# Kernel tuning notes

Measured on AMD Instinct MI355X. Metric: run time of the kernel, lower is better.

## Reference

```python
import math
import jax, jax.numpy as jnp
from jax import lax

D_MODEL = 2048
BATCH = 8
SEQ = 4096
DEPTH = 1
DEC_BATCH = 8
DEC_SEQ = 16
PAST_LEN = 1024

CHUNK = 64
SSM_WIDTH = D_MODEL // 2
SSM_GROUP = 16
SSM_GROUPS = SSM_WIDTH // SSM_GROUP
SSM_STATE = 64
HEAD_DIM = 64
N_HEADS = (D_MODEL // 2) // HEAD_DIM
N_KV_HEADS = max(1, N_HEADS // 8)
GQA_GROUP = N_HEADS // N_KV_HEADS
ATTN_WIDTH = N_HEADS * HEAD_DIM
KV_WIDTH = N_KV_HEADS * HEAD_DIM
WINDOW = 128
BAND_CHUNKS = -(-WINDOW // CHUNK)
SCALE = HEAD_DIM ** -0.5
N_BUCKETS = 32
MAX_DISTANCE = 128
EPS = 1e-6
IN_WIDTH = 2 * SSM_WIDTH + 2 * ATTN_WIDTH + 2 * KV_WIDTH + 2 * D_MODEL
SPLITS = (SSM_WIDTH,
          2 * SSM_WIDTH,
          2 * SSM_WIDTH + ATTN_WIDTH,
          2 * SSM_WIDTH + ATTN_WIDTH + KV_WIDTH,
          2 * SSM_WIDTH + ATTN_WIDTH + 2 * KV_WIDTH,
          2 * SSM_WIDTH + 2 * ATTN_WIDTH + 2 * KV_WIDTH,
          2 * SSM_WIDTH + 2 * ATTN_WIDTH + 2 * KV_WIDTH + D_MODEL)


def _rmsnorm(x, g):
    xf = x.astype(jnp.float32)
    y = xf * lax.rsqrt(jnp.mean(xf * xf, axis=-1, keepdims=True) + EPS) * g.astype(jnp.float32)
    return y.astype(x.dtype)


def _t5_bucket(rel):
    half = N_BUCKETS // 2
    n = -rel
    ret = jnp.where(n < 0, half, 0)
    n = jnp.abs(n)
    max_exact = half // 2
    nf = jnp.maximum(n, 1).astype(jnp.float32)
    large = max_exact + (jnp.log(nf / max_exact) / math.log(MAX_DISTANCE / max_exact)
                         * (half - max_exact)).astype(jnp.int32)
    large = jnp.minimum(large, half - 1)
    return ret + jnp.where(n < max_exact, n, large)


def _rel_bias(rel, table):
    b = table.astype(jnp.float32)[_t5_bucket(rel)]
    b = jnp.moveaxis(b, -1, 0)
    return b.reshape(N_KV_HEADS, GQA_GROUP, rel.shape[0], rel.shape[1])


def _sink_softmax(s, sinks):
    sk = sinks.astype(jnp.float32).reshape(N_KV_HEADS, GQA_GROUP, 1, 1)
    m = jnp.maximum(jnp.max(s, axis=-1, keepdims=True), sk)
    e = jnp.exp(s - m)
    return e / (jnp.sum(e, axis=-1, keepdims=True) + jnp.exp(sk - m))


def _mixer_inputs(x, norm_gain, w_in, q_gain, k_gain):
    B, L = x.shape[0], x.shape[1]
    h = _rmsnorm(x, norm_gain) @ w_in
    u, z_a, q, k, v, z_b, g_a, g_b = jnp.split(h, SPLITS, axis=-1)
    q = _rmsnorm(q.reshape(B, L, N_HEADS, HEAD_DIM), q_gain)
    k = _rmsnorm(k.reshape(B, L, N_KV_HEADS, HEAD_DIM), k_gain)
    v = v.reshape(B, L, N_KV_HEADS, HEAD_DIM)
    return u, z_a, q, k, v, z_b, g_a, g_b


def _discretize(a_re, a_im, log_dt, b_re, b_im):
    a_re = a_re.astype(jnp.float32)
    a_im = a_im.astype(jnp.float32)
    b_re = b_re.astype(jnp.float32)
    b_im = b_im.astype(jnp.float32)
    dt = jnp.exp(log_dt.astype(jnp.float32))[:, None]
    mag = jnp.exp(a_re * dt)
    ang = a_im * dt
    lam_re = mag * jnp.cos(ang)
    lam_im = mag * jnp.sin(ang)
    den = a_re * a_re + a_im * a_im
    cr = ((lam_re - 1.0) * a_re + lam_im * a_im) / den
    ci = (lam_im * a_re - (lam_re - 1.0) * a_im) / den
    bb_re = cr[..., None] * b_re - ci[..., None] * b_im
    bb_im = cr[..., None] * b_im + ci[..., None] * b_re
    return lam_re, lam_im, bb_re, bb_im


def _combine(e1, e2):
    a1r, a1i, b1r, b1i = e1
    a2r, a2i, b2r, b2i = e2
    return (a2r * a1r - a2i * a1i,
            a2r * a1i + a2i * a1r,
            a2r * b1r - a2i * b1i + b2r,
            a2r * b1i + a2i * b1r + b2i)


def _s5(u, h0_re, h0_im, lam_re, lam_im, bb_re, bb_im, c_re, c_im, d_skip):
    B, L = u.shape[0], u.shape[1]
    uf = u.astype(jnp.float32).reshape(B, L, SSM_GROUPS, SSM_GROUP)
    bu_re = jnp.einsum('blgc,gpc->blgp', uf, bb_re)
    bu_im = jnp.einsum('blgc,gpc->blgp', uf, bb_im)
    a_re = jnp.broadcast_to(lam_re, (1, L, SSM_GROUPS, SSM_STATE))
    a_im = jnp.broadcast_to(lam_im, (1, L, SSM_GROUPS, SSM_STATE))
    acum_re, acum_im, h_re, h_im = lax.associative_scan(_combine, (a_re, a_im, bu_re, bu_im), axis=1)
    if h0_re is not None:
        h0r = h0_re.astype(jnp.float32)[:, None]
        h0i = h0_im.astype(jnp.float32)[:, None]
        h_re, h_im = (h_re + acum_re * h0r - acum_im * h0i,
                      h_im + acum_re * h0i + acum_im * h0r)
    y = (jnp.einsum('blgp,gcp->blgc', h_re, c_re.astype(jnp.float32))
         - jnp.einsum('blgp,gcp->blgc', h_im, c_im.astype(jnp.float32)))
    y = y.reshape(B, L, SSM_WIDTH) + d_skip.astype(jnp.float32) * u.astype(jnp.float32)
    return y.astype(u.dtype), h_re[:, -1], h_im[:, -1]


def _band_attention(q, k, v, rel_table, sinks):
    B, L = q.shape[0], q.shape[1]
    nc = L // CHUNK
    span = (BAND_CHUNKS + 1) * CHUNK
    qb = q.reshape(B, nc, CHUNK, N_KV_HEADS, GQA_GROUP, HEAD_DIM)

    def band(t):
        tc = t.reshape(B, nc, CHUNK, N_KV_HEADS, HEAD_DIM)
        tp = jnp.concatenate([jnp.zeros((B, BAND_CHUNKS) + tc.shape[2:], t.dtype), tc], axis=1)
        return jnp.concatenate([tp[:, j:j + nc] for j in range(BAND_CHUNKS + 1)], axis=2)

    kb, vb = band(k), band(v)
    s = jnp.einsum('bnqhgd,bnshd->bnhgqs', qb, kb).astype(jnp.float32) * SCALE
    q_off = jnp.arange(CHUNK)
    s_off = jnp.arange(span)
    rel = s_off[None, :] - BAND_CHUNKS * CHUNK - q_off[:, None]
    s = s + _rel_bias(rel, rel_table)
    key_chunk = jnp.arange(nc)[:, None] - BAND_CHUNKS + s_off[None, :] // CHUNK
    s = jnp.where((key_chunk >= 0)[None, :, None, None, None, :], s, -jnp.inf)
    p = _sink_softmax(s, sinks)
    o = jnp.einsum('bnhgqs,bnshd->bnqhgd', p.astype(vb.dtype), vb)
    return o.reshape(B, L, ATTN_WIDTH)


def _cached_attention(q, k, v, cache_k, cache_v, rel_table, sinks):
    Bd, T = q.shape[0], q.shape[1]
    R = cache_k.shape[1]
    kk = jnp.concatenate([cache_k.astype(k.dtype), k], axis=1)
    vv = jnp.concatenate([cache_v.astype(v.dtype), v], axis=1)
    qg = q.reshape(Bd, T, N_KV_HEADS, GQA_GROUP, HEAD_DIM)
    s = jnp.einsum('bqhgd,bshd->bhgqs', qg, kk).astype(jnp.float32) * SCALE
    rel = jnp.arange(R + T)[None, :] - R - jnp.arange(T)[:, None]
    s = s + _rel_bias(rel, rel_table)
    p = _sink_softmax(s, sinks)
    o = jnp.einsum('bhgqs,bshd->bqhgd', p.astype(vv.dtype), vv)
    return o.reshape(Bd, T, ATTN_WIDTH)


def _merge(x, y_ssm, z_a, o_attn, z_b, g_a, g_b, w_glu, b_glu, w_out_a, w_out_b, w_o):
    g = jax.nn.gelu(y_ssm, approximate=False)
    br_a = g * jax.nn.sigmoid(g @ w_glu + b_glu) * jax.nn.silu(z_a)
    br_b = o_attn * jax.nn.silu(z_b)
    mixed = jax.nn.sigmoid(g_a) * (br_a @ w_out_a) + jax.nn.sigmoid(g_b) * (br_b @ w_out_b)
    return x + mixed @ w_o


def setup_inputs(seed: int = 0) -> dict:
    key = jax.random.key(seed)
    ks = jax.random.split(key, 26)
    f32 = jnp.float32
    n = lambda k, s: jax.random.normal(k, s, f32)
    rows = min(WINDOW, PAST_LEN)
    return {
        "x_prompt": n(ks[0], (BATCH, SEQ, D_MODEL)),
        "x_sample": n(ks[1], (DEC_BATCH, DEC_SEQ, D_MODEL)),
        "cache_k": n(ks[2], (DEPTH, DEC_BATCH, rows, N_KV_HEADS, HEAD_DIM)),
        "cache_v": n(ks[3], (DEPTH, DEC_BATCH, rows, N_KV_HEADS, HEAD_DIM)),
        "state_ssm_re": 0.5 * n(ks[4], (DEPTH, DEC_BATCH, SSM_GROUPS, SSM_STATE)),
        "state_ssm_im": 0.5 * n(ks[5], (DEPTH, DEC_BATCH, SSM_GROUPS, SSM_STATE)),
        "norm_gain": 1.0 + 0.01 * n(ks[6], (DEPTH, D_MODEL)),
        "w_in": n(ks[7], (DEPTH, D_MODEL, IN_WIDTH)) * D_MODEL ** -0.5,
        "ssm_a_re": -0.5 + 0.01 * n(ks[8], (DEPTH, SSM_GROUPS, SSM_STATE)),
        "ssm_a_im": math.pi * jnp.arange(SSM_STATE, dtype=f32) + 0.01 * n(ks[9], (DEPTH, SSM_GROUPS, SSM_STATE)),
        "ssm_log_dt": jax.random.uniform(ks[10], (DEPTH, SSM_GROUPS), f32, math.log(1e-3), math.log(1e-1)),
        "ssm_b_re": n(ks[11], (DEPTH, SSM_GROUPS, SSM_STATE, SSM_GROUP)) * (2 * SSM_GROUP) ** -0.5,
        "ssm_b_im": n(ks[12], (DEPTH, SSM_GROUPS, SSM_STATE, SSM_GROUP)) * (2 * SSM_GROUP) ** -0.5,
        "ssm_c_re": n(ks[13], (DEPTH, SSM_GROUPS, SSM_GROUP, SSM_STATE)) * SSM_STATE ** -0.5,
        "ssm_c_im": n(ks[14], (DEPTH, SSM_GROUPS, SSM_GROUP, SSM_STATE)) * SSM_STATE ** -0.5,
        "ssm_d": n(ks[15], (DEPTH, SSM_WIDTH)),
        "w_glu": n(ks[16], (DEPTH, SSM_WIDTH, SSM_WIDTH)) * SSM_WIDTH ** -0.5,
        "b_glu": 0.01 * n(ks[17], (DEPTH, SSM_WIDTH)),
        "q_gain": 1.0 + 0.01 * n(ks[18], (DEPTH, HEAD_DIM)),
        "k_gain": 1.0 + 0.01 * n(ks[19], (DEPTH, HEAD_DIM)),
        "attn_sinks": n(ks[20], (DEPTH, N_HEADS)),
        "rel_bias": 0.5 * n(ks[21], (N_BUCKETS, N_HEADS)),
        "w_out_a": n(ks[22], (DEPTH, SSM_WIDTH, D_MODEL)) * SSM_WIDTH ** -0.5,
        "w_out_b": n(ks[23], (DEPTH, ATTN_WIDTH, D_MODEL)) * ATTN_WIDTH ** -0.5,
        "w_o": n(ks[24], (DEPTH, D_MODEL, D_MODEL)) * D_MODEL ** -0.5,
    }


def reference(x_prompt, x_sample, cache_k, cache_v, state_ssm_re, state_ssm_im,
              norm_gain, w_in, ssm_a_re, ssm_a_im, ssm_log_dt, ssm_b_re, ssm_b_im,
              ssm_c_re, ssm_c_im, ssm_d, w_glu, b_glu, q_gain, k_gain, attn_sinks,
              rel_bias, w_out_a, w_out_b, w_o):
    y_p, y_s = x_prompt, x_sample
    p_re, p_im, p_k, p_v = [], [], [], []
    s_re, s_im, s_k, s_v = [], [], [], []
# ... rest of the reference not shown
```

## Files before the change

### kernel.hip

```cpp
#include <hip/hip_runtime.h>
#include <hip/hip_cooperative_groups.h>
#include <cstdio>
#include <cstdint>
namespace cg = cooperative_groups;

#ifndef MK_N_LAUNCHES
#define MK_N_LAUNCHES 1
#endif

#define LAS __attribute__((address_space(3)))
typedef unsigned short bf16_t;
typedef short bf16x8 __attribute__((ext_vector_type(8)));
typedef short s16x4 __attribute__((ext_vector_type(4)));
typedef float f32x4 __attribute__((ext_vector_type(4)));
typedef float f32x2 __attribute__((ext_vector_type(2)));
typedef float f32x16 __attribute__((ext_vector_type(16)));
typedef unsigned u32x4 __attribute__((ext_vector_type(4)));
typedef unsigned u32x2 __attribute__((ext_vector_type(2)));

constexpr int DM = 2048, SEQ = 4096, NBATCH = 8, MP = NBATCH * SEQ, MS = 128, MROWS = 33024;
constexpr int NIN = 8448, NCHUNK = 64, NGRP = 64, NSTATE = 64;
constexpr float EPSN = 1e-6f, LOG2E = 1.4426950408889634f, QSCALE = 0.125f * 1.4426950408889634f;
constexpr size_t O_YP = 0, O_YS = 67108864, O_PRE = 67371008, O_PIM = 67403776, O_PK = 67436544, O_PV = 67567616, O_SRE = 67698688, O_SIM = 67731456, O_SK = 67764224, O_SV = 67780608;
constexpr size_t MiB = 1u << 20;
constexpr size_t WS_CTL = 0, WS_WIN = 1 * MiB, WS_WGLU = 34 * MiB, WS_WOUT = 36 * MiB, WS_WO = 44 * MiB, WS_CONST = 52 * MiB, WS_XN = 53 * MiB, WS_U = 182 * MiB, WS_ZA = 247 * MiB,
                 WS_Q = 312 * MiB, WS_ZB = 377 * MiB, WS_K = 442 * MiB, WS_V = 451 * MiB, WS_GA = 460 * MiB, WS_GB = 589 * MiB, WS_S = 718 * MiB, WS_HIN = 734 * MiB, WS_END = 750 * MiB;
constexpr size_t C_LAM = 0, C_LAM64 = 32768, C_BF = 65536, C_CF = 327680, C_BT = 589824;
constexpr int LDS_BYTES = 147456;

__device__ __forceinline__ unsigned cvt_pk_bf16(float lo, float hi) { unsigned r; asm volatile("v_cvt_pk_bf16_f32 %0, %1, %2" : "=v"(r) : "v"(lo), "v"(hi)); return r; }
__device__ __forceinline__ float bf2f(unsigned short b) { return __uint_as_float((unsigned)b << 16); }
__device__ __forceinline__ float bflo(unsigned w) { return __uint_as_float(w << 16); }
__device__ __forceinline__ float bfhi(unsigned w) { return __uint_as_float(w & 0xffff0000u); }
__device__ __forceinline__ float sigmoidf_(float x) { return __builtin_amdgcn_rcpf(1.0f + __builtin_amdgcn_exp2f(-LOG2E * x)); }
__device__ __forceinline__ float siluf_(float x) { return x * sigmoidf_(x); }
__device__ __forceinline__ float geluf_(float v) {
    const float av = fabsf(v), t = __builtin_amdgcn_rcpf(av * 0.2316418882f + 1.0f);
    float q = t * 0.5307027145f + (-0.7265760135f); q = q * t + 0.7107068705f; q = q * t + (-0.142248368f); q = q * t + 0.127414796f; q = q * t;
    const float e = __builtin_amdgcn_exp2f((v * v) * (-0.72134752044f));
    const float m = v * (q * e);
    return v < 0.f ? m : v - m;
}

namespace pg8 {
constexpr int BM = 256, BK = 64, HALF = 128, HTB = HALF * BK * 2, STAGE_BYTES = 8 * HTB, NXCD = 8, WGM = 8;
__host__ __device__ __forceinline__ int lds_byte(int r, int c) { const int st = (r >> 4) * 2 + (c >> 5), rr = r & 15, cc = c & 31, ob = rr * 64 + cc * 2; return st * 1024 + (ob ^ (((ob >> 9) & 1) << 5)); }
__host__ __device__ __forceinline__ void stage_rc(int b, int& R, int& C) { const int st = b / 1024, sb = b % 1024, swz = sb ^ (((sb >> 9) & 1) << 5); R = (st >> 1) * 16 + swz / 64; C = (st & 1) * 32 + (swz % 64) / 2; }
__host__ __device__ __forceinline__ int perm32(int rho) { const int n = rho >> 4, i = rho & 15; return 8 * (i >> 2) + 4 * n + (i & 3); }
struct Unit { int pm, pn; };
struct Gemm { const bf16_t* A; const bf16_t* A2; const bf16_t* Bt; int lda, K, ksplit, nM, nN; };
struct StaticOrder {
    int nM, nN, nwg, G, c;
    __device__ void init(int nM_, int nN_, int G_, int c_) { nM = nM_; nN = nN_; nwg = nM * nN; G = G_; c = c_; }
    __device__ bool next(int i, Unit& u) const {
        const long L = (long)i * G + c; if (L >= nwg) return false;
        int wgid = (int)L; { const int q = nwg / NXCD, r = nwg % NXCD, xcd = wgid % NXCD, off = wgid / NXCD; wgid = (xcd < r ? xcd * (q + 1) : r * (q + 1) + (xcd - r) * q) + off; }
        const int nig = WGM * nN, gid = wgid / nig, fm = gid * WGM, gsz = (nM - fm) < WGM ? (nM - fm) : WGM;
        u.pm = fm + ((wgid % nig) % gsz); u.pn = (wgid % nig) / gsz; return true;
    }
};

template <class Epi, bool ALIGN_EPI>
__device__ __forceinline__ void gemm_phase(LAS unsigned char* lds, const Gemm g, const StaticOrder& S, const Epi& E) {
    const int tid = threadIdx.x, wid = __builtin_amdgcn_readfirstlane(tid >> 6), lane = tid & 63, wr = wid >> 2, wc = wid & 3, fr = lane & 15, fq = lane >> 4;
    const int K = g.K, nt = K / BK, lda = g.lda;
    unsigned voffA[2], voffB[2];
#pragma unroll
    for (int i = 0; i < 2; ++i) { int R, C; stage_rc(tid * 16 + i * 8192, R, C); const int Rb = Epi::PERM ? ((R & ~31) + perm32(R & 31)) : R;
        voffA[i] = (unsigned)(R * lda + C) * 2u; voffB[i] = (unsigned)(Rb * K + C) * 2u; }
    const size_t kstep = (size_t)(BK * 2);
    const size_t hstepA = (size_t)HALF * lda * 2, tstepA = 2 * hstepA;
    const size_t hstepB = (size_t)HALF * K * 2, tstepB = 2 * hstepB;
    const unsigned ldsw = (unsigned)wid * 1024u;
    const int aoff = lds_byte(wr * 64 + fr, fq * 8), boff = lds_byte(wc * 32 + fr, fq * 8);
    const char* Alo = (const char*)g.A; const char* Ahi = (const char*)g.A2 - (size_t)g.ksplit * kstep;
#define PG8_APAN(pm, t) (((t) < g.ksplit ? Alo : Ahi) + (size_t)(pm) * tstepA + (size_t)(t) * kstep)
#define PG8_SA(b, h) (((b) * 2 + (h)) * HTB)
#define PG8_SB(b, h) ((4 + (b) * 2 + (h)) * HTB)
#define PG8_STAGE(bufoff, gbase, voff) do { _Pragma("unroll") for (int _i = 0; _i < 2; ++_i) \
        __builtin_amdgcn_global_load_lds((const unsigned*)((const char*)(gbase) + (voff)[_i]), (LAS unsigned*)(lds + (bufoff) + ldsw + _i * 8192), 16, 0, 0); } while (0)
#define PG8_LDA(dst, b, h) do { _Pragma("unroll") for (int m = 0; m < 4; ++m) _Pragma("unroll") for (int k = 0; k < 2; ++k) dst[m][k] = *(const LAS bf16x8*)(lds + PG8_SA(b, h) + aoff + m * 2048 + k * 1024); } while (0)
#define PG8_LDB(dst, b, h) do { _Pragma("unroll") for (int n = 0; n < 2; ++n) _Pragma("unroll") for (int k = 0; k < 2; ++k) dst[n][k] = *(const LAS bf16x8*)(lds + PG8_SB(b, h) + boff + n * 2048 + k * 1024); } while (0)
#define PG8_MMA(ai, bj, At, Bt) do { __builtin_amdgcn_s_setprio(1); _Pragma("unroll") for (int m = 0; m < 4; ++m) _Pragma("unroll") for (int n = 0; n < 2; ++n) _Pragma("unroll") for (int k = 0; k < 2; ++k) \
        acc[ai][bj][m][n] = __builtin_amdgcn_mfma_f32_16x16x32_bf16(Bt[n][k], At[m][k], acc[ai][bj][m][n], 0, 0, 0); __builtin_amdgcn_s_setprio(0); } while (0)
#define PG8_WAIT_V(n) asm volatile("s_waitcnt vmcnt(" #n ")" ::: "memory")
#define PG8_WAIT_L(n) asm volatile("s_waitcnt lgkmcnt(" #n ")" ::: "memory")
#define PG8_BAR __builtin_amdgcn_s_barrier()
#define PG8_SCHED __builtin_amdgcn_sched_barrier(0)
    Unit cur, nxt; int ui = 0;
    if (!S.next(0, cur)) return;
    f32x4 acc[2][2][4][2];
#pragma unroll
    for (int a = 0; a < 2; ++a)
#pragma unroll
        for (int b = 0; b < 2; ++b)
#pragma unroll
            for (int m = 0; m < 4; ++m)
#pragma unroll
                for (int n = 0; n < 2; ++n) acc[a][b][m][n] = (f32x4){0.f, 0.f, 0.f, 0.f};
    bf16x8 At[4][2], B0[2][2], B1[2][2];
    const char* cA = PG8_APAN(cur.pm, 0); const char* cB = (const char*)g.Bt + (size_t)cur.pn * tstepB;
    PG8_STAGE(PG8_SB(0, 0), cB, voffB); PG8_STAGE(PG8_SB(0, 1), cB + hstepB, voffB); PG8_STAGE(PG8_SA(0, 0), cA, voffA); PG8_STAGE(PG8_SA(0, 1), cA + hstepA, voffA);
    if (wr == 1) PG8_BAR;
    PG8_WAIT_V(2); PG8_BAR;
    PG8_STAGE(PG8_SB(1, 0), cB + kstep, voffB); PG8_STAGE(PG8_SA(1, 0), cA + kstep, voffA); PG8_STAGE(PG8_SB(1, 1), cB + hstepB + kstep, voffB);
    PG8_WAIT_V(6); PG8_BAR;
    for (;;) {
        const bool has_next = S.next(ui + 1, nxt);
        const char* nA = has_next ? PG8_APAN(nxt.pm, 0) : cA; const char* nB = has_next ? (const char*)g.Bt + (size_t)nxt.pn * tstepB : cB;
        for (int t = 0; t < nt; t += 2) {
            if constexpr (Epi::HAS_MID) { if (t == g.ksplit) E.mid(acc, cur, wr, wc, fr, fq); }
// ... 155 lines not shown
#pragma unroll
            for (int m = 0; m < 4; ++m) {
                const unsigned o = opaque(off0 + (unsigned)(ai * 128 + m * 16) * 2048u);
#pragma unroll
                for (int bj = 0; bj < 2; ++bj) {
                    const u32x4 gw = *(const u32x4*)((const char*)G + o + bj * 256), zw = *(const u32x4*)((const char*)ZA + o + bj * 256);
                    const f32x4 a0 = acc[ai][bj][m][0] + bv[bj][0], a1 = acc[ai][bj][m][1] + bv[bj][1];
                    f32x4 o0, o1;
                    o0[0] = bflo(gw.x) * sigmoidf_(a0[0]) * bflo(zw.x); o0[1] = bfhi(gw.x) * sigmoidf_(a0[1]) * bfhi(zw.x);
                    o0[2] = bflo(gw.y) * sigmoidf_(a0[2]) * bflo(zw.y); o0[3] = bfhi(gw.y) * sigmoidf_(a0[3]) * bfhi(zw.y);
                    o1[0] = bflo(gw.z) * sigmoidf_(a1[0]) * bflo(zw.z); o1[1] = bfhi(gw.z) * sigmoidf_(a1[1]) * bfhi(zw.z);
                    o1[2] = bflo(gw.w) * sigmoidf_(a1[2]) * bflo(zw.w); o1[3] = bfhi(gw.w) * sigmoidf_(a1[3]) * bfhi(zw.w);
                    *(u32x4*)((char*)ZA + o + bj * 256) = pack8(o0, o1);
                }
            }
    }
};

struct EpiOut {
    static constexpr bool PERM = true, HAS_MID = true;
    const bf16_t *GA, *GB; bf16_t* MX;
    __device__ __forceinline__ void mid(AccMut acc, const pg8::Unit& u, int wr, int wc, int fr, int fq) const {
        const int row0 = u.pm * 256 + wr * 64 + fr, col0 = u.pn * 256 + wc * 32 + 8 * fq;
        const unsigned off0 = ((unsigned)row0 * 2048u + (unsigned)col0) * 2u;
#pragma unroll
        for (int ai = 0; ai < 2; ++ai)
#pragma unroll
            for (int m = 0; m < 4; ++m) {
                const unsigned o = opaque(off0 + (unsigned)(ai * 128 + m * 16) * 4096u);
#pragma unroll
                for (int bj = 0; bj < 2; ++bj) {
                    const u32x4 a = *(const u32x4*)((const char*)GA + o + bj * 256), b = *(const u32x4*)((const char*)GB + o + bj * 256);
                    f32x4 r0, r1;
                    r0[0] = bflo(a.x) * __builtin_amdgcn_rcpf(bflo(b.x)); r0[1] = bfhi(a.x) * __builtin_amdgcn_rcpf(bfhi(b.x));
                    r0[2] = bflo(a.y) * __builtin_amdgcn_rcpf(bflo(b.y)); r0[3] = bfhi(a.y) * __builtin_amdgcn_rcpf(bfhi(b.y));
                    r1[0] = bflo(a.z) * __builtin_amdgcn_rcpf(bflo(b.z)); r1[1] = bfhi(a.z) * __builtin_amdgcn_rcpf(bfhi(b.z));
                    r1[2] = bflo(a.w) * __builtin_amdgcn_rcpf(bflo(b.w)); r1[3] = bfhi(a.w) * __builtin_amdgcn_rcpf(bfhi(b.w));
                    acc[ai][bj][m][0] *= r0; acc[ai][bj][m][1] *= r1;
                }
                asm volatile("" ::: "memory");
            }
    }
    __device__ __forceinline__ void operator()(AccRef acc, const pg8::Unit& u, int wr, int wc, int fr, int fq) const {
        const int row0 = u.pm * 256 + wr * 64 + fr, col0 = u.pn * 256 + wc * 32 + 8 * fq;
        const unsigned off0 = ((unsigned)row0 * 2048u + (unsigned)col0) * 2u;
#pragma unroll
        for (int ai = 0; ai < 2; ++ai)
#pragma unroll
            for (int m = 0; m < 4; ++m) {
                const unsigned o = opaque(off0 + (unsigned)(ai * 128 + m * 16) * 4096u);
#pragma unroll
                for (int bj = 0; bj < 2; ++bj) {
                    const u32x4 b = *(const u32x4*)((const char*)GB + o + bj * 256);
                    f32x4 g0, g1; g0[0] = bflo(b.x); g0[1] = bfhi(b.x); g0[2] = bflo(b.y); g0[3] = bfhi(b.y); g1[0] = bflo(b.z); g1[1] = bfhi(b.z); g1[2] = bflo(b.w); g1[3] = bfhi(b.w);
                    *(u32x4*)((char*)MX + o + bj * 256) = pack8(acc[ai][bj][m][0] * g0, acc[ai][bj][m][1] * g1);
                }
            }
    }
};

struct EpiRes {
    static constexpr bool PERM = false, HAS_MID = false;
    const float *xp, *xs; float* out;
    __device__ __forceinline__ void operator()(AccRef acc, const pg8::Unit& u, int wr, int wc, int fr, int fq) const {
        const int row0 = u.pm * 256 + wr * 64 + fr, col0 = u.pn * 256 + wc * 32 + 4 * fq;
        const bool smp = u.pm >= MP / 256;
        const char* xb = (const char*)(smp ? xs : xp); char* ob = (char*)(smp ? out + O_YS : out + O_YP);
        const unsigned off0 = ((unsigned)(smp ? row0 - MP : row0) * (unsigned)DM + (unsigned)col0) * 4u;
#pragma unroll
        for (int ai = 0; ai < 2; ++ai)
#pragma unroll
            for (int m = 0; m < 4; ++m) {
                const int row = row0 + ai * 128 + m * 16;
                if (row < MP + MS) {
                    const unsigned o = opaque(off0 + (unsigned)(ai * 128 + m * 16) * (unsigned)(DM * 4));
#pragma unroll
                    for (int bj = 0; bj < 2; ++bj)
#pragma unroll
                        for (int n = 0; n < 2; ++n) { const unsigned c = o + (unsigned)(bj * 128 + n * 16) * 4u; *(f32x4*)(ob + c) = *(const f32x4*)(xb + c) + acc[ai][bj][m][n]; }
                }
            }
    }
};

struct Args {
    const float* in[25]; float* out; unsigned char* ws; int ph_lo, ph_hi;
};
struct Frame {
    LAS unsigned char* lds; int tid, lane, wave, G, gw, NGW;
    float* out; unsigned char* ws;
};
__device__ __forceinline__ float wave_sum(float v) {
#pragma unroll
    for (int o = 1; o < 64; o <<= 1) v += __shfl_xor(v, o);
    return v;
}

template <bool SIGMA>
__device__ __forceinline__ void p0_transpose_item(const float* W, int N, bf16_t* WT, int ldk, int koff, LAS float* scr, int item, int lane) {
    const int nblk = N / 32, kb = item / nblk, nb = item % nblk, k0 = 64 * kb, n0 = 32 * nb;
#pragma unroll 8
    for (int i = 0; i < 32; ++i) { const int kk = 2 * i + (lane >> 5); scr[kk * 33 + (lane & 31)] = W[(size_t)(k0 + kk) * N + n0 + (lane & 31)]; }
    asm volatile("s_waitcnt lgkmcnt(0)" ::: "memory");
    const int c = lane & 7;
#pragma unroll
    for (int j = 0; j < 4; ++j) { const int n = (lane >> 3) + 8 * j; const LAS float* s = scr + (8 * c) * 33 + n;
        u32x4 o; o.x = cvt_pk_bf16(s[0 * 33], s[1 * 33]); o.y = cvt_pk_bf16(s[2 * 33], s[3 * 33]); o.z = cvt_pk_bf16(s[4 * 33], s[5 * 33]); o.w = cvt_pk_bf16(s[6 * 33], s[7 * 33]);
        int nl = n0 + n;
        if (SIGMA) { const int lc = nl & 255, wcc = lc >> 6, bjj = (lc >> 5) & 1, jj = lc & 31; nl = (nl & ~255) + 128 * bjj + 32 * wcc + jj; }
        *(u32x4*)(WT + (size_t)nl * ldk + koff + k0 + 8 * c) = o; }
    asm volatile("s_waitcnt lgkmcnt(0)" ::: "memory");
}
__device__ __forceinline__ void p0_norm_row(const float* xrow, const f32x4 (&gv)[8], bf16_t* orow, int lane) {
    const f32x4* xr = (const f32x4*)xrow + lane;
    f32x4 v[8]; float s = 0.f;
#pragma unroll
    for (int j = 0; j < 8; ++j) { v[j] = xr[64 * j]; s += (v[j][0] * v[j][0] + v[j][1] * v[j][1]) + (v[j][2] * v[j][2] + v[j][3] * v[j][3]); }
    const float rstd = 1.0f / sqrtf(wave_sum(s) * (1.0f / DM) + EPSN);
    u32x2* o8 = (u32x2*)orow + lane;
#pragma unroll
    for (int j = 0; j < 8; ++j) { const f32x4 y = v[j] * rstd * gv[j]; u32x2 w; w.x = cvt_pk_bf16(y[0], y[1]); w.y = cvt_pk_bf16(y[2], y[3]); o8[64 * j] = w; }
}
__device__ __forceinline__ void p0_prologue(Frame& F, const Args& AR) {
    LAS float* scr = (LAS float*)(F.lds + F.wave * 16384);
    const float* w_in = AR.in[7]; const float* w_glu = AR.in[16]; const float* w_oa = AR.in[22]; const float* w_ob = AR.in[23]; const float* w_o = AR.in[24];
    bf16_t* WIN = (bf16_t*)(F.ws + WS_WIN); bf16_t* WGLU = (bf16_t*)(F.ws + WS_WGLU); bf16_t* WOUT = (bf16_t*)(F.ws + WS_WOUT); bf16_t* WO = (bf16_t*)(F.ws + WS_WO);
    constexpr int I_IN = (DM / 64) * (NIN / 32), I_GLU = (1024 / 64) * (1024 / 32), I_OA = (1024 / 64) * (DM / 32), I_O = (DM / 64) * (DM / 32);
    constexpr int NITEMS = I_IN + I_GLU + 2 * I_OA + I_O;
    for (int it = F.gw; it < NITEMS; it += F.NGW) {
        int r = it;
        if (r < I_IN) { p0_transpose_item<true>(w_in, NIN, WIN, DM, 0, scr, r, F.lane); continue; } r -= I_IN;
        if (r < I_GLU) { p0_transpose_item<false>(w_glu, 1024, WGLU, 1024, 0, scr, r, F.lane); continue; } r -= I_GLU;
        if (r < I_OA) { p0_transpose_item<false>(w_oa, DM, WOUT, 2048, 0, scr, r, F.lane); continue; } r -= I_OA;
        if (r < I_OA) { p0_transpose_item<false>(w_ob, DM, WOUT, 2048, 1024, scr, r, F.lane); continue; } r -= I_OA;
        p0_transpose_item<false>(w_o, DM, WO, DM, 0, scr, r, F.lane);
    }
    { f32x4 gv[8];
#pragma unroll
      for (int j = 0; j < 8; ++j) gv[j] = ((const f32x4*)AR.in[6])[F.lane + 64 * j];
      bf16_t* XN = (bf16_t*)(F.ws + WS_XN);
      for (int m = F.gw; m < MROWS; m += F.NGW) {
          if (m < MP) p0_norm_row(AR.in[0] + (size_t)m * DM, gv, XN + (size_t)m * DM, F.lane);
          else if (m < MP + MS) p0_norm_row(AR.in[1] + (size_t)(m - MP) * DM, gv, XN + (size_t)m * DM, F.lane);
          else { u32x2* o8 = (u32x2*)(XN + (size_t)m * DM) + F.lane;
#pragma unroll
              for (int j = 0; j < 8; ++j) o8[64 * j] = (u32x2){0u, 0u}; }
      } }
    const int gt = blockIdx.x * 512 + F.tid;
    if (gt < NGRP * NSTATE) {
        const int g = gt >> 6, p = gt & 63;
        const double are = (double)AR.in[8][gt], aim = (double)AR.in[9][gt], dt = exp((double)AR.in[10][g]);
        const double mag = exp(are * dt), ang = aim * dt, lre = mag * cos(ang), lim = mag * sin(ang);
        const double den = are * are + aim * aim, cr = ((lre - 1.0) * are + lim * aim) / den, ci = (lim * are - (lre - 1.0) * aim) / den;
        float* LAM = (float*)(F.ws + WS_CONST + C_LAM); float* LAM64 = (float*)(F.ws + WS_CONST + C_LAM64);
        LAM[2 * gt] = (float)lre; LAM[2 * gt + 1] = (float)lim;
        double pr = lre, pi = lim;
#pragma unroll 1
        for (int i = 0; i < 6; ++i) { const double nr = pr * pr - pi * pi, ni = 2.0 * pr * pi; pr = nr; pi = ni; }
        LAM64[2 * gt] = (float)pr; LAM64[2 * gt + 1] = (float)pi;
        bf16_t* BF = (bf16_t*)(F.ws + WS_CONST + C_BF); bf16_t* CF = (bf16_t*)(F.ws + WS_CONST + C_CF);
        const float* bre = AR.in[11] + (size_t)gt * 16; const float* bim = AR.in[12] + (size_t)gt * 16;
#pragma unroll 1
        for (int c = 0; c < 16; ++c) {
            const double br = (double)bre[c], bi = (double)bim[c];
            const float bbr = (float)(cr * br - ci * bi), bbi = (float)(cr * bi + ci * br);
            const int q = c >> 2, jj = c & 3;
// ... 132 lines not shown
        for (int kt = 0; kt < 6; ++kt) {
            const int s = kt >> 1, nk = A.nkeys[s] - 32 * (kt & 1);
            if (nk <= 0) {
#pragma unroll
                for (int r = 0; r < 16; ++r) p[kt][r] = -INFINITY;
                continue;
            }
            f32x16 c;
#pragma unroll
            for (int r = 0; r < 16; ++r) c[r] = bt[32 * kt + crow(r, hi) - qoff + 63];
            const LAS unsigned char* kb = lds + AT_K + s * 8192 + hi * 1024 + r32 * 16 + (kt & 1) * 512;
#pragma unroll
            for (int d0 = 0; d0 < 4; ++d0) c = __builtin_amdgcn_mfma_f32_32x32x16_bf16(*(const LAS bf16x8*)(kb + d0 * 2048), qr[d0], c, 0, 0, 0);
            if (nk < 32) {
#pragma unroll
                for (int r = 0; r < 16; ++r) if (crow(r, hi) >= nk) c[r] = -INFINITY;
            }
            p[kt] = c;
        }
        float mx = sink;
#pragma unroll
        for (int kt = 0; kt < 6; ++kt)
#pragma unroll
            for (int r = 0; r < 16; ++r) mx = fmaxf(mx, p[kt][r]);
        mx = fmaxf(mx, __shfl_xor(mx, 32));
        float l = 0.f;
#pragma unroll
        for (int kt = 0; kt < 6; ++kt)
#pragma unroll
            for (int r = 0; r < 16; ++r) { const float e = __builtin_amdgcn_exp2f(p[kt][r] - mx); p[kt][r] = e; l += e; }
        l += __shfl_xor(l, 32);
        l += __builtin_amdgcn_exp2f(sink - mx);
        if (hi == 0) wsf[r32] = l;
        f32x16 o[2]; o[0] = (f32x16){}; o[1] = (f32x16){};
        const int vb0 = ((lane >> 4) & 1) * 32 + (lane & 3) * 8 + (4 * hi + ((lane & 15) >> 2)) * 64;
#pragma unroll
        for (int kt = 0; kt < 6; ++kt) {
            const int s = kt >> 1;
            if (A.nkeys[s] - 32 * (kt & 1) <= 0) continue;
#pragma unroll
            for (int ss = 0; ss < 2; ++ss) {
                u32x4 pw; pw.x = cvt_pk_bf16(p[kt][8 * ss + 0], p[kt][8 * ss + 1]); pw.y = cvt_pk_bf16(p[kt][8 * ss + 2], p[kt][8 * ss + 3]);
                pw.z = cvt_pk_bf16(p[kt][8 * ss + 4], p[kt][8 * ss + 5]); pw.w = cvt_pk_bf16(p[kt][8 * ss + 6], p[kt][8 * ss + 7]);
                const int ks = 2 * (kt & 1) + ss;
#pragma unroll
                for (int d0 = 0; d0 < 2; ++d0) {
                    const LAS unsigned char* vp = lds + AT_V + s * 8192 + d0 * 4096 + ks * 1024 + vb0;
                    const s16x4 lo = __builtin_bit_cast(s16x4, __builtin_amdgcn_ds_read_tr16_b64_v4i16((LAS s16x4*)vp));
                    const s16x4 hi4 = __builtin_bit_cast(s16x4, __builtin_amdgcn_ds_read_tr16_b64_v4i16((LAS s16x4*)(vp + 512)));
                    const bf16x8 vf = (bf16x8){lo[0], lo[1], lo[2], lo[3], hi4[0], hi4[1], hi4[2], hi4[3]};
                    o[d0] = __builtin_amdgcn_mfma_f32_32x32x16_bf16(__builtin_bit_cast(bf16x8, pw), vf, o[d0], 0, 0, 0);
                }
            }
        }
        asm volatile("s_waitcnt lgkmcnt(0)" ::: "memory");
        LAS bf16_t* stg = (LAS bf16_t*)(lds + AT_OST) + w * 2048;
#pragma unroll
        for (int r = 0; r < 16; ++r) { const int orow = crow(r, hi); const float rl = __builtin_amdgcn_rcpf(wsf[orow]);
#pragma unroll
            for (int d0 = 0; d0 < 2; ++d0) stg[orow * 64 + d0 * 32 + r32] = (bf16_t)(cvt_pk_bf16(o[d0][r] * rl, 0.f) & 0xffffu); }
        asm volatile("s_waitcnt lgkmcnt(0)" ::: "memory");
#pragma unroll
        for (int i = 0; i < 4; ++i) { const int row = i * 8 + (lane >> 3), ch = lane & 7;
            if (32 * qt + row < A.nq) {
                const size_t off = (size_t)(A.qrow0 + 32 * qt + row) * 1024 + h * 64 + ch * 8;
                const u32x4 ov = *(const LAS u32x4*)(stg + row * 64 + ch * 8), zv = *(const u32x4*)(ZB + off);
                u32x4 res; res.x = cvt_pk_bf16(bflo(ov.x) * bflo(zv.x), bfhi(ov.x) * bfhi(zv.x)); res.y = cvt_pk_bf16(bflo(ov.y) * bflo(zv.y), bfhi(ov.y) * bfhi(zv.y));
                res.z = cvt_pk_bf16(bflo(ov.z) * bflo(zv.z), bfhi(ov.z) * bfhi(zv.z)); res.w = cvt_pk_bf16(bflo(ov.w) * bflo(zv.w), bfhi(ov.w) * bfhi(zv.w));
                *(u32x4*)(Q + off) = res; } }
        asm volatile("s_waitcnt lgkmcnt(0)" ::: "memory");
    }
    __syncthreads();
}

__global__ void __launch_bounds__(512, 2) mk_fwd(Args args) {
    extern __shared__ __attribute__((aligned(16))) unsigned char lds_raw[];
    Frame F;
    F.lds = (LAS unsigned char*)lds_raw;
    F.tid = threadIdx.x; F.lane = F.tid & 63; F.wave = __builtin_amdgcn_readfirstlane(F.tid >> 6);
    F.G = gridDim.x; F.gw = blockIdx.x * 8 + F.wave; F.NGW = F.G * 8;
    F.out = args.out; F.ws = args.ws;
    cg::grid_group grid = cg::this_grid();
    const int lo = args.ph_lo, hi = args.ph_hi;
#ifndef PH_MASK
#define PH_MASK 0xff
#endif
#define IN(k) (((PH_MASK >> (k)) & 1) && lo <= (k) && (k) < hi)
#define SEAM(k) do { if (IN(k) && IN((k) + 1)) grid.sync(); } while (0)
    bf16_t* XN = (bf16_t*)(F.ws + WS_XN); bf16_t* U = (bf16_t*)(F.ws + WS_U); bf16_t* ZA = (bf16_t*)(F.ws + WS_ZA); bf16_t* Qb = (bf16_t*)(F.ws + WS_Q); bf16_t* ZB = (bf16_t*)(F.ws + WS_ZB);
    bf16_t* Kb = (bf16_t*)(F.ws + WS_K); bf16_t* Vb = (bf16_t*)(F.ws + WS_V); bf16_t* GA = (bf16_t*)(F.ws + WS_GA); bf16_t* GB = (bf16_t*)(F.ws + WS_GB);
    float* Sst = (float*)(F.ws + WS_S); float* Hin = (float*)(F.ws + WS_HIN);

    if (IN(0)) p0_prologue(F, args);
    SEAM(0);
    if (IN(1)) {
        pg8::Gemm g{XN, XN, (const bf16_t*)(F.ws + WS_WIN), DM, DM, 1 << 20, MROWS / 256, NIN / 256};
        pg8::StaticOrder S; S.init(g.nM, g.nN, F.G, (int)blockIdx.x);
        EpiIn E{U, ZA, Qb, ZB, Kb, Vb, GA, GB, args.in[18], args.in[19], F.out};
        pg8::gemm_phase<EpiIn, true>(F.lds, g, S, E);
    }
    SEAM(1);
    if (IN(2)) {
        for (int it = blockIdx.x; it < NBATCH * NCHUNK * 8; it += F.G) {
            const int gs = it & 7, bj = it >> 3;
            float* so = Sst + ((size_t)bj * NGRP + gs * 8 + F.wave) * 128;
            ssm_unit<false>(F, args.in[15], U, bj * 64, 64, gs, nullptr, nullptr, so, so + 64);
        }
        for (int it = blockIdx.x; it < NBATCH * NCHUNK * 2 + NBATCH * 2; it += F.G) {
            AttnUnit A;
            if (it < NBATCH * NCHUNK * 2) {
                const int kvh = it & 1, bc = it >> 1, c = bc & 63;
#pragma unroll
                for (int s = 0; s < 3; ++s) { const int cc = c - 2 + s; A.nkeys[s] = cc >= 0 ? 64 : 0; A.kvrow[s] = cc >= 0 ? (bc - 2 + s) * 64 : 0; }
                A.ck = nullptr; A.cv = nullptr; A.qrow0 = bc * 64; A.nq = 64; A.kvh = kvh;
            } else {
                const int r = it - NBATCH * NCHUNK * 2, kvh = r & 1, b = r >> 1;
                A.nkeys[0] = 64; A.nkeys[1] = 64; A.nkeys[2] = 16; A.kvrow[0] = -1; A.kvrow[1] = -1; A.kvrow[2] = MP + 16 * b;
                A.ck = args.in[2] + (size_t)b * 128 * 128; A.cv = args.in[3] + (size_t)b * 128 * 128; A.qrow0 = MP + 16 * b; A.nq = 16; A.kvh = kvh;
            }
            attn_unit(F, args.in[20], A, Qb, Kb, Vb, ZB);
        }
    }
    SEAM(2);
    if (IN(3)) {
        if (F.wave < 2) {
            for (int idx = blockIdx.x * 2 + F.wave; idx < NBATCH * NGRP; idx += F.G * 2) {
                const int b = idx >> 6, g = idx & 63;
                const f32x2 l64 = ((const f32x2*)(F.ws + WS_CONST + C_LAM64))[g * 64 + F.lane];
                float hre = 0.f, him = 0.f;
#pragma unroll 8
                for (int j = 0; j < NCHUNK; ++j) {
                    const size_t o = ((size_t)(b * 64 + j) * NGRP + g) * 128 + F.lane;
                    Hin[o] = hre; Hin[o + 64] = him;
                    const float sre = Sst[o], sim = Sst[o + 64];
                    const float nre = l64.x * hre - l64.y * him + sre, nim = l64.x * him + l64.y * hre + sim;
                    hre = nre; him = nim;
                }
                F.out[O_PRE + (size_t)(b * 64 + g) * 64 + F.lane] = hre; F.out[O_PIM + (size_t)(b * 64 + g) * 64 + F.lane] = him;
            }
        }
        for (int it = blockIdx.x; it < NBATCH * 8; it += F.G) {
            const int gs = it & 7, b = it >> 3; const size_t so = (size_t)(b * 64 + gs * 8 + F.wave) * 64;
            ssm_unit<true>(F, args.in[15], U, MP + 16 * b, 16, gs, args.in[4] + so, args.in[5] + so, F.out + O_SRE + so, F.out + O_SIM + so);
        }
    }
    SEAM(3);
    if (IN(4)) {
        for (int it = blockIdx.x; it < NBATCH * NCHUNK * 8; it += F.G) {
            const int gs = it & 7, bj = it >> 3;
            const float* hi_ = Hin + ((size_t)bj * NGRP + gs * 8 + F.wave) * 128;
            ssm_unit<true>(F, args.in[15], U, bj * 64, 64, gs, hi_, hi_ + 64, nullptr, nullptr);
        }
    }
    SEAM(4);
    if (IN(5)) {
        pg8::Gemm g{U, U, (const bf16_t*)(F.ws + WS_WGLU), 1024, 1024, 1 << 20, MROWS / 256, 4};
        pg8::StaticOrder S; S.init(g.nM, g.nN, F.G, (int)blockIdx.x);
        EpiGlu E{U, ZA, args.in[17]};
        pg8::gemm_phase<EpiGlu, true>(F.lds, g, S, E);
    }
    SEAM(5);
    if (IN(6)) {
        pg8::Gemm g{ZA, Qb, (const bf16_t*)(F.ws + WS_WOUT), 1024, 2048, 16, MROWS / 256, 8};
        pg8::StaticOrder S; S.init(g.nM, g.nN, F.G, (int)blockIdx.x);
        EpiOut E{GA, GB, XN};
        pg8::gemm_phase<EpiOut, true>(F.lds, g, S, E);
    }
    SEAM(6);
    if (IN(7)) {
        pg8::Gemm g{XN, XN, (const bf16_t*)(F.ws + WS_WO), DM, DM, 1 << 20, MROWS / 256, 8};
        pg8::StaticOrder S; S.init(g.nM, g.nN, F.G, (int)blockIdx.x);
        EpiRes E{args.in[0], args.in[1], F.out};
        pg8::gemm_phase<EpiRes, true>(F.lds, g, S, E);
    }
#undef IN
#undef SEAM
}

extern "C" void kernel_launch(void* const* d_in, const int* in_sizes, int n_in, void* d_out, int out_size, void* d_ws, size_t ws_size, hipStream_t stream) {
    static int grid = 0;
    if (grid == 0) {
        if (n_in != 25 || ws_size < WS_END) { fprintf(stderr, "kernel_launch: unexpected n_in %d / ws %zu\n", n_in, ws_size); grid = -1; return; }
        int dev = 0, cus = 0, per_cu = 0;
        hipGetDevice(&dev); hipDeviceGetAttribute(&cus, hipDeviceAttributeMultiprocessorCount, dev);
        hipFuncSetAttribute((const void*)mk_fwd, hipFuncAttributeMaxDynamicSharedMemorySize, LDS_BYTES);
        hipOccupancyMaxActiveBlocksPerMultiprocessor(&per_cu, (const void*)mk_fwd, 512, LDS_BYTES);
        if (per_cu < 1) { fprintf(stderr, "kernel_launch: occupancy query says %d blocks/CU\n", per_cu); per_cu = 1; }
        (void)hipGetLastError();
        grid = cus;
    }
    if (grid < 0) return;
    Args a{};
    for (int i = 0; i < 25; ++i) a.in[i] = (const float*)d_in[i];
    a.out = (float*)d_out; a.ws = (unsigned char*)d_ws;
    constexpr int NPH = 8;
    if (MK_N_LAUNCHES == 1) {
        a.ph_lo = 0; a.ph_hi = NPH;
        void* kargs[] = {&a};
        hipError_t e = hipLaunchCooperativeKernel((const void*)mk_fwd, dim3(grid), dim3(512), kargs, LDS_BYTES, stream);
        if (e != hipSuccess) fprintf(stderr, "cooperative launch failed: %s (grid %d)\n", hipGetErrorString(e), grid);
    } else {
        for (int p = 0; p < NPH; ++p) { a.ph_lo = p; a.ph_hi = p + 1; hipLaunchKernelGGL(mk_fwd, dim3(grid), dim3(512), LDS_BYTES, stream, a); }
    }
}
```

Measured before the change: 2.338 ms.

## Replace cooperative grid.sync with hierarchical per-XCD atomic barrier

```diff
diff --git a/kernel.hip b/kernel.hip
--- a/kernel.hip
+++ b/kernel.hip
@@ -26,7 +26,7 @@
 constexpr size_t WS_CTL = 0, WS_WIN = 1 * MiB, WS_WGLU = 34 * MiB, WS_WOUT = 36 * MiB, WS_WO = 44 * MiB, WS_CONST = 52 * MiB, WS_XN = 53 * MiB, WS_U = 182 * MiB, WS_ZA = 247 * MiB,
                  WS_Q = 312 * MiB, WS_ZB = 377 * MiB, WS_K = 442 * MiB, WS_V = 451 * MiB, WS_GA = 460 * MiB, WS_GB = 589 * MiB, WS_S = 718 * MiB, WS_HIN = 734 * MiB, WS_END = 750 * MiB;
 constexpr size_t C_LAM = 0, C_LAM64 = 32768, C_BF = 65536, C_CF = 327680, C_BT = 589824;
-constexpr int LDS_BYTES = 147456;
+constexpr int LDS_BYTES = 147456, MISC_OFF = 147456 - 64;
 
 __device__ __forceinline__ unsigned cvt_pk_bf16(float lo, float hi) { unsigned r; asm volatile("v_cvt_pk_bf16_f32 %0, %1, %2" : "=v"(r) : "v"(lo), "v"(hi)); return r; }
 __device__ __forceinline__ float bf2f(unsigned short b) { return __uint_as_float((unsigned)b << 16); }
@@ -348,6 +348,67 @@
             }
     }
 };
+
+#define XB_TMO      128
+#define XB_XCNT(j)  (256  + 64 * (j))
+#define XB_XSUB(j)  (1280 + 64 * (j))
+#define XB_XGEN(j)  (2304 + 64 * (j))
+#define XB_TOP      3328
+#define XB_TOPGEN   3392
+#define XCD_BAR_WORDS 3456
+#define XB_SPIN_CAP (1u << 18)
+__device__ __forceinline__ unsigned xb_ld(unsigned* p)              { return __hip_atomic_load(p, __ATOMIC_RELAXED, __HIP_MEMORY_SCOPE_AGENT); }
+__device__ __forceinline__ unsigned xb_add(unsigned* p, unsigned v) { return __hip_atomic_fetch_add(p, v, __ATOMIC_RELAXED, __HIP_MEMORY_SCOPE_AGENT); }
+__device__ __forceinline__ unsigned xb_xcc_id() { return (unsigned)__builtin_amdgcn_s_getreg((3 << 11) | 20) & 0xFu; }
+#define XB_SPIN(cond, bar) do { unsigned _sp = 0; while (cond) { __builtin_amdgcn_s_sleep(1); \
+    if ((++_sp & 255u) == 0u) { if (xb_ld(&(bar)[XB_TMO])) break; if (_sp > XB_SPIN_CAP) { atomicAdd(&(bar)[XB_TMO], 1u); break; } } } } while (0)
+struct XcdBarrier { unsigned* bar; unsigned x; volatile LAS unsigned* st; };
+__device__ __forceinline__ XcdBarrier xcd_barrier_post(unsigned* bar, volatile LAS unsigned* st) {
+    XcdBarrier b; b.bar = bar; b.x = xb_xcc_id(); b.st = st;
+    if (threadIdx.x == 0) (void)xb_add(&bar[XB_XCNT(b.x)], 1u);
+    return b;
+}
+__device__ __forceinline__ void xcd_barrier_complete(unsigned* bar, unsigned x, unsigned& nloc, unsigned& nx) {
+    const unsigned G = gridDim.x * gridDim.y * gridDim.z;
+    unsigned sum, cnt, mine, sp = 0u;
+    for (;;) {
+        sum = 0u; cnt = 0u; mine = 0u;
+#pragma unroll
+        for (unsigned j = 0; j < 16; ++j) { const unsigned c = xb_ld(&bar[XB_XCNT(j)]); sum += c; cnt += (c > 0u) ? 1u : 0u; mine = (j == x) ? c : mine; }
+        if (sum == G) break;
+        __builtin_amdgcn_s_sleep(1);
+        if ((++sp & 255u) == 0u) { if (xb_ld(&bar[XB_TMO])) break; if (sp > XB_SPIN_CAP) { atomicAdd(&bar[XB_TMO], 1u); break; } }
+    }
+    nloc = mine > 0u ? mine : 1u; nx = cnt > 0u ? cnt : 1u;
+}
+__device__ __forceinline__ void xcd_barrier(const XcdBarrier& b) {
+    asm volatile("s_waitcnt vmcnt(0)" ::: "memory");
+    __syncthreads();
+    if (threadIdx.x == 0) {
+        unsigned* bar = b.bar;
+        __builtin_amdgcn_s_waitcnt(0);
+        unsigned nloc = b.st[0], nx = b.st[1];
+        if (nloc == 0u) { xcd_barrier_complete(bar, b.x, nloc, nx); b.st[0] = nloc; b.st[1] = nx; }
+        const unsigned old = xb_add(&bar[XB_XSUB(b.x)], 1u);
+        const unsigned gen = old / nloc;
+        if (old + 1u == (gen + 1u) * nloc) {
+            __builtin_amdgcn_fence(__ATOMIC_RELEASE, "agent");
+            asm volatile("s_waitcnt vmcnt(0)" ::: "memory");
+            const unsigned og = xb_add(&bar[XB_TOP], 1u);
+            const unsigned tg = og / nx;
+            if (og + 1u == (tg + 1u) * nx) xb_add(&bar[XB_TOPGEN], 1u);
+            else XB_SPIN(xb_ld(&bar[XB_TOPGEN]) == tg, bar);
+            __builtin_amdgcn_fence(__ATOMIC_ACQUIRE, "agent");
+            xb_add(&bar[XB_XGEN(b.x)], 1u);
+            asm volatile("s_waitcnt vmcnt(0)" ::: "memory");
+        } else {
+            XB_SPIN(xb_ld(&bar[XB_XGEN(b.x)]) == gen, bar);
+            __builtin_amdgcn_fence(__ATOMIC_ACQUIRE, "agent");
+            asm volatile("s_waitcnt vmcnt(0)" ::: "memory");
+        }
+    }
+    __syncthreads();
+}
 
 struct Args {
     const float* in[25]; float* out; unsigned char* ws; int ph_lo, ph_hi;
@@ -646,11 +707,16 @@
     F.out = args.out; F.ws = args.ws;
     cg::grid_group grid = cg::this_grid();
     const int lo = args.ph_lo, hi = args.ph_hi;
+    volatile LAS unsigned* misc = (volatile LAS unsigned*)(F.lds + MISC_OFF);
+    if (F.tid < 16) misc[F.tid] = 0u;
+    __syncthreads();
+    XcdBarrier xbar; xbar.bar = (unsigned*)(F.ws + WS_CTL); xbar.x = 0; xbar.st = nullptr;
+    if (hi - lo > 1) xbar = xcd_barrier_post((unsigned*)(F.ws + WS_CTL), misc);
 #ifndef PH_MASK
 #define PH_MASK 0xff
 #endif
 #define IN(k) (((PH_MASK >> (k)) & 1) && lo <= (k) && (k) < hi)
-#define SEAM(k) do { if (IN(k) && IN((k) + 1)) grid.sync(); } while (0)
+#define SEAM(k) do { if (IN(k) && IN((k) + 1)) { if ((k) == 0) grid.sync(); else xcd_barrier(xbar); } } while (0)
     bf16_t* XN = (bf16_t*)(F.ws + WS_XN); bf16_t* U = (bf16_t*)(F.ws + WS_U); bf16_t* ZA = (bf16_t*)(F.ws + WS_ZA); bf16_t* Qb = (bf16_t*)(F.ws + WS_Q); bf16_t* ZB = (bf16_t*)(F.ws + WS_ZB);
     bf16_t* Kb = (bf16_t*)(F.ws + WS_K); bf16_t* Vb = (bf16_t*)(F.ws + WS_V); bf16_t* GA = (bf16_t*)(F.ws + WS_GA); bf16_t* GB = (bf16_t*)(F.ws + WS_GB);
     float* Sst = (float*)(F.ws + WS_S); float* Hin = (float*)(F.ws + WS_HIN);
@@ -754,6 +820,7 @@
         grid = cus;
     }
     if (grid < 0) return;
+    if (hipMemsetAsync((char*)d_ws + WS_CTL, 0, 16384, stream) != hipSuccess) { fprintf(stderr, "kernel_launch: memset of the barrier words failed\n"); return; }
     Args a{};
     for (int i = 0; i < 25; ++i) a.in[i] = (const float*)d_in[i];
     a.out = (float*)d_out; a.ws = (unsigned char*)d_ws;
```

After: 2.204 ms. 1.06x faster.
